# Kernel tuning notes

Hardware: AMD Instinct MI355X
Metric: run time of the kernel (lower is better)

## Reference

```python
import math
import jax, jax.numpy as jnp
from jax import lax
import numpy as np

D_MODEL = 1024
BATCH = 32
SEQ = 2048
DEPTH = 4

GRID_W = 64
CTX_LEN = 256
ROPE_THETA = 10000.0
EPS = 1e-6
NEG_INF = -1e30
Q_BLOCK = 128
D_FF = 4 * D_MODEL

MLA_HEADS = 8
MLA_NOPE = 64
MLA_ROPE = 32
MLA_V = 64
MLA_Q_RANK = 256
MLA_KV_RANK = 128
MLA_SCALE = (MLA_NOPE + MLA_ROPE) ** -0.5
DIFF_HEADS = 4
DIFF_HD = 64
DIFF_SCALE = DIFF_HD ** -0.5
GQA_HEADS = 8
GQA_KV_HEADS = 2
GQA_GROUP = GQA_HEADS // GQA_KV_HEADS
GQA_HD = 64
NA_HEADS = 8
NA_HD = 64
NA_WIN_ROWS = 8
NA_WIN_COLS = 16
NA_COL_CHUNK = 16
NA_COL_BAND = NA_COL_CHUNK + NA_WIN_COLS
HEAD_SCALE = GQA_HD ** -0.5

EVEN_SPLITS = (MLA_Q_RANK, MLA_KV_RANK, MLA_ROPE,
               DIFF_HEADS * 2 * DIFF_HD, DIFF_HEADS * 2 * DIFF_HD, DIFF_HEADS * 2 * DIFF_HD)
EVEN_IN = sum(EVEN_SPLITS)
EVEN_MIX = MLA_HEADS * MLA_V + DIFF_HEADS * 2 * DIFF_HD
ODD_SPLITS = (GQA_HEADS * GQA_HD, GQA_KV_HEADS * GQA_HD, GQA_KV_HEADS * GQA_HD,
              NA_HEADS * NA_HD, NA_HEADS * NA_HD, NA_HEADS * NA_HD)
ODD_IN = sum(ODD_SPLITS)
ODD_MIX = GQA_HEADS * GQA_HD + NA_HEADS * NA_HD


def rms_norm(x, g):
    xf = x.astype(jnp.float32)
    y = xf * lax.rsqrt(jnp.mean(xf * xf, axis=-1, keepdims=True) + EPS)
    return (y * g.astype(jnp.float32)).astype(x.dtype)


def modulate(u, shift, scale):
    return u * (1 + scale) + shift


def split_cols(p, sizes):
    return jnp.split(p, np.cumsum(sizes)[:-1].tolist(), axis=-1)


def axial_angles(seq_len, rot_dim):
    t = jnp.arange(seq_len, dtype=jnp.int32)
    row = (t // GRID_W).astype(jnp.float32)
    col = (t % GRID_W).astype(jnp.float32)
    n = rot_dim // 4
    inv = ROPE_THETA ** (-jnp.arange(n, dtype=jnp.float32) / n)
    return jnp.concatenate([row[:, None] * inv, col[:, None] * inv], axis=-1)


def apply_rope(x, ang):
    half = x.shape[-1] // 2
    shape = (1, ang.shape[0]) + (1,) * (x.ndim - 3) + (half,)
    cos = jnp.cos(ang).reshape(shape).astype(x.dtype)
    sin = jnp.sin(ang).reshape(shape).astype(x.dtype)
    x1, x2 = x[..., :half], x[..., half:]
    return jnp.concatenate([x1 * cos - x2 * sin, x2 * cos + x1 * sin], axis=-1)


def sweep_query_blocks(fn, *qs):
    b, s = qs[0].shape[:2]
    nb = s // Q_BLOCK
    blocks = tuple(jnp.moveaxis(q.reshape((b, nb, Q_BLOCK) + q.shape[2:]), 1, 0) for q in qs)
    out = lax.map(lambda a: fn(*a), blocks)
    out = jnp.moveaxis(out, 0, 1)
    return out.reshape((b, s) + out.shape[3:])


def attend_mla(q_nope, q_rope, k_nope, k_rope, v):
    s = (jnp.einsum('bqhd,bkhd->bhqk', q_nope, k_nope)
         + jnp.einsum('bqhr,bkr->bhqk', q_rope, k_rope)).astype(jnp.float32) * MLA_SCALE
    p = jax.nn.softmax(s, axis=-1).astype(v.dtype)
    return jnp.einsum('bhqk,bkhd->bqhd', p, v)


def attend_diff(q, k, v, lam):
    s = jnp.einsum('bqhmd,bkhmd->bhmqk', q, k).astype(jnp.float32) * DIFF_SCALE
    p = jax.nn.softmax(s, axis=-1)
    p = p[:, :, 0] - lam * p[:, :, 1]
    return jnp.einsum('bhqk,bkhv->bqhv', p.astype(v.dtype), v)


def attend_gqa(q, k, v):
    s = jnp.einsum('bqhgd,bkhd->bhgqk', q, k).astype(jnp.float32) * HEAD_SCALE
    p = jax.nn.softmax(s, axis=-1).astype(v.dtype)
    return jnp.einsum('bhgqk,bkhd->bqhgd', p, v)


def neighbourhood_attention(q, k, v, k_ctx, v_ctx, rpb):
    b, s, h, d = q.shape
    rows = s // GRID_W
    win_r = min(NA_WIN_ROWS, rows)
    n_chunks = GRID_W // NA_COL_CHUNK
    q_col = np.arange(GRID_W).reshape(n_chunks, NA_COL_CHUNK)
    band_start = np.clip(q_col[:, 0] - NA_WIN_COLS // 2, 0, GRID_W - NA_COL_BAND)
    key_col = band_start[:, None] + np.arange(NA_COL_BAND)
    win_start = np.clip(q_col - NA_WIN_COLS // 2, 0, GRID_W - NA_WIN_COLS)
    col_mask = ((key_col[:, None, :] >= win_start[..., None])
                & (key_col[:, None, :] < win_start[..., None] + NA_WIN_COLS))
    rel_col_idx = np.clip(key_col[:, None, :] - q_col[..., None] + NA_WIN_COLS - 1,
                          0, 2 * NA_WIN_COLS - 2)
    kg = k.reshape(b, rows, GRID_W, h, d)
    vg = v.reshape(b, rows, GRID_W, h, d)
    qg = q.reshape(b, rows, n_chunks, NA_COL_CHUNK, h, d)
    n_ctx = k_ctx.shape[1]

    def row_block(args):
        r, q_row = args
        r0 = jnp.clip(r - win_r // 2, 0, rows - win_r)
        k_band = lax.dynamic_slice_in_dim(kg, r0, win_r, axis=1)
        v_band = lax.dynamic_slice_in_dim(vg, r0, win_r, axis=1)
        k_sub = k_band[:, :, key_col]
        v_sub = v_band[:, :, key_col]
        s_loc = jnp.einsum('bjqhd,bijkhd->bhjqik', q_row, k_sub).astype(jnp.float32) * HEAD_SCALE
        rel_row = r0 + jnp.arange(win_r) - r + NA_WIN_ROWS - 1
        bias = rpb[:, rel_row[None, None, :, None], rel_col_idx[:, :, None, :]]
        s_loc = jnp.where(col_mask[:, :, None, :], s_loc + bias[None].astype(jnp.float32), NEG_INF)
        s_loc = s_loc.reshape(b, h, n_chunks, NA_COL_CHUNK, win_r * NA_COL_BAND)
        s_ctx = jnp.einsum('bjqhd,bkhd->bhjqk', q_row, k_ctx).astype(jnp.float32) * HEAD_SCALE
        p = jax.nn.softmax(jnp.concatenate([s_ctx, s_loc], axis=-1), axis=-1).astype(v.dtype)
        p_ctx = p[..., :n_ctx]
        p_loc = p[..., n_ctx:].reshape(b, h, n_chunks, NA_COL_CHUNK, win_r, NA_COL_BAND)
        return (jnp.einsum('bhjqk,bkhd->bjqhd', p_ctx, v_ctx)
                + jnp.einsum('bhjqik,bijkhd->bjqhd', p_loc, v_sub))

    out = lax.map(row_block, (jnp.arange(rows), jnp.moveaxis(qg, 1, 0)))
    return jnp.moveaxis(out, 0, 1).reshape(b, s, h, d)


def even_mixer(a_lat, a_ctx, w_in, w_out, mla_q_norm, mla_w_uq, mla_kv_norm, mla_w_ukv,
               diff_lambda, diff_subln, lam_init, ang_mla, ang_head, want_ctx):
    lp = diff_lambda.astype(jnp.float32)
    lam = jnp.exp(jnp.sum(lp[0] * lp[1])) - jnp.exp(jnp.sum(lp[2] * lp[3])) + lam_init

    def project(a, rope):
        b, t, _ = a.shape
        cq, ckv, kr, dq, dk, dv = split_cols(a @ w_in, EVEN_SPLITS)
        q = (rms_norm(cq, mla_q_norm) @ mla_w_uq).reshape(b, t, MLA_HEADS, MLA_NOPE + MLA_ROPE)
        kv = (rms_norm(ckv, mla_kv_norm) @ mla_w_ukv).reshape(b, t, MLA_HEADS, MLA_NOPE + MLA_V)
        qn, qr = q[..., :MLA_NOPE], q[..., MLA_NOPE:]
        kn, v = kv[..., :MLA_NOPE], kv[..., MLA_NOPE:]
        dq = dq.reshape(b, t, DIFF_HEADS, 2, DIFF_HD)
        dk = dk.reshape(b, t, DIFF_HEADS, 2, DIFF_HD)
        dv = dv.reshape(b, t, DIFF_HEADS, 2 * DIFF_HD)
        if rope:
            qr, kr = apply_rope(qr, ang_mla), apply_rope(kr, ang_mla)
            dq, dk = apply_rope(dq, ang_head), apply_rope(dk, ang_head)
        return qn, qr, kn, kr, v, dq, dk, dv

    def merge(o_mla, o_diff):
        b, t = o_mla.shape[:2]
        o_diff = rms_norm(o_diff, diff_subln) * (1.0 - lam_init)
        return jnp.concatenate([o_mla.reshape(b, t, -1), o_diff.reshape(b, t, -1)], axis=-1) @ w_out

    qn_c, qr_c, kn_c, kr_c, v_c, dq_c, dk_c, dv_c = project(a_ctx, False)
    qn, qr, kn, kr, v, dq, dk, dv = project(a_lat, True)
    cat = lambda u, w: jnp.concatenate([u, w], axis=1)
    kn_all, kr_all, v_all = cat(kn_c, kn), cat(kr_c, kr), cat(v_c, v)
    dk_all, dv_all = cat(dk_c, dk), cat(dv_c, dv)
    o_lat = merge(sweep_query_blocks(lambda a, b: attend_mla(a, b, kn_all, kr_all, v_all), qn, qr),
                  sweep_query_blocks(lambda a: attend_diff(a, dk_all, dv_all, lam), dq))
    o_ctx = None
    if want_ctx:
        o_ctx = merge(attend_mla(qn_c, qr_c, kn_c, kr_c, v_c), attend_diff(dq_c, dk_c, dv_c, lam))
    return o_lat, o_ctx


def odd_mixer(a_lat, a_ctx, w_in, w_out, gqa_qk_norm, na_rpb, ang_head, want_ctx):
    def project(a, rope):
        b, t, _ = a.shape
        gq, gk, gv, nq, nk, nv = split_cols(a @ w_in, ODD_SPLITS)
        gq = rms_norm(gq.reshape(b, t, GQA_KV_HEADS, GQA_GROUP, GQA_HD), gqa_qk_norm[0])
        gk = rms_norm(gk.reshape(b, t, GQA_KV_HEADS, GQA_HD), gqa_qk_norm[1])
        gv = gv.reshape(b, t, GQA_KV_HEADS, GQA_HD)
        nq = nq.reshape(b, t, NA_HEADS, NA_HD)
        nk = nk.reshape(b, t, NA_HEADS, NA_HD)
        nv = nv.reshape(b, t, NA_HEADS, NA_HD)
        if rope:
            gq, gk = apply_rope(gq, ang_head), apply_rope(gk, ang_head)
        return gq, gk, gv, nq, nk, nv

    def merge(o_gqa, o_na):
        b, t = o_gqa.shape[:2]
        return jnp.concatenate([o_gqa.reshape(b, t, -1), o_na.reshape(b, t, -1)], axis=-1) @ w_out

    gq_c, gk_c, gv_c, nq_c, nk_c, nv_c = project(a_ctx, False)
    gq, gk, gv, nq, nk, nv = project(a_lat, True)
    gk_all = jnp.concatenate([gk_c, gk], axis=1)
    gv_all = jnp.concatenate([gv_c, gv], axis=1)
    o_lat = merge(sweep_query_blocks(lambda a: attend_gqa(a, gk_all, gv_all), gq),
                  neighbourhood_attention(nq, nk, nv, nk_c, nv_c, na_rpb))
    o_ctx = None
    if want_ctx:
        o_ctx = merge(attend_gqa(gq_c, gk_c, gv_c), attend_gqa(nq_c[:, :, :, None], nk_c, nv_c))
    return o_lat, o_ctx


def channel_mixer(a, w1, w2):
    return jnp.square(jax.nn.relu(a @ w1)) @ w2


def setup_inputs(seed: int = 0) -> dict:
    key = jax.random.key(seed)
    ks = jax.random.split(key, 22)
    n_even, n_odd = (DEPTH + 1) // 2, DEPTH // 2
    f32 = jnp.float32
    nrm = lambda k, shape: jax.random.normal(k, shape, f32)
    lin = lambda k, shape, fan_in: nrm(k, shape) * fan_in ** -0.5
    gain = lambda k, shape: 1.0 + 0.02 * nrm(k, shape)
    return {
        'x': nrm(ks[0], (BATCH, SEQ, D_MODEL)),
        'c': nrm(ks[1], (BATCH, D_MODEL)),
        'ctx': nrm(ks[2], (BATCH, CTX_LEN, D_MODEL)),
        'c_ctx': nrm(ks[3], (D_MODEL,)),
        'w_ada': lin(ks[4], (DEPTH, D_MODEL, 6 * D_MODEL), D_MODEL),
        'b_ada': 0.01 * nrm(ks[5], (DEPTH, 6 * D_MODEL)),
        'norm_g': gain(ks[6], (DEPTH, 4, D_MODEL)),
        'w_ff1': lin(ks[7], (DEPTH, D_MODEL, D_FF), D_MODEL),
        'w_ff2': lin(ks[8], (DEPTH, D_FF, D_MODEL), D_FF),
        'w_in_even': lin(ks[9], (n_even, D_MODEL, EVEN_IN), D_MODEL),
        'w_out_even': lin(ks[10], (n_even, EVEN_MIX, D_MODEL), EVEN_MIX),
        'mla_q_norm': gain(ks[11], (n_even, MLA_Q_RANK)),
        'mla_w_uq': lin(ks[12], (n_even, MLA_Q_RANK, MLA_HEADS * (MLA_NOPE + MLA_ROPE)), MLA_Q_RANK),
# ... rest of the reference not shown
```

## Files before the change

### kernel.hip

```cpp
#include <hip/hip_runtime.h>
#include <hip/hip_cooperative_groups.h>
#include <cstdio>
#include <cstdint>
namespace cg = cooperative_groups;
namespace pg8 {
#define PG8_LAS __attribute__((address_space(3)))
typedef unsigned short bf16_t;
typedef short bf16x8 __attribute__((ext_vector_type(8)));
typedef float f32x4 __attribute__((ext_vector_type(4)));
typedef unsigned u32x4 __attribute__((ext_vector_type(4)));
constexpr int BM = 256, BK = 64, HALF = 128, HTB = HALF * BK * 2  , STAGE_BYTES = 8 * HTB, NXCD = 8, WGM = 8;

__host__ __device__ __forceinline__ int lds_byte(int r, int c) { const int st = (r >> 4) * 2 + (c >> 5), rr = r & 15, cc = c & 31, ob = rr * 64 + cc * 2; return st * 1024 + (ob ^ (((ob >> 9) & 1) << 5)); }
__host__ __device__ __forceinline__ void stage_rc(int b, int& R, int& C) { const int st = b / 1024, sb = b % 1024, swz = sb ^ (((sb >> 9) & 1) << 5); R = (st >> 1) * 16 + swz / 64; C = (st & 1) * 32 + (swz % 64) / 2; }
__host__ __device__ __forceinline__ int perm32(int rho) { const int n = rho >> 4, i = rho & 15; return 8 * (i >> 2) + 4 * n + (i & 3); }

struct Unit { int pm, pn; };
struct Gemm { const bf16_t* A; const bf16_t* Bt; int M, N, K, lda; };

struct StaticOrder {
    int nM, nN, nwg, G, c;
    __host__ __device__ void init(int M, int N, int G_, int c_) { nM = M / BM; nN = N / BM; nwg = nM * nN; G = G_; c = c_; }
    __host__ __device__ bool next(int i, Unit& u) const {
        const long L = (long)i * G + c; if (L >= nwg) return false;
// ... 231 lines not shown
                __syncthreads();
                const int kb = F.wave * 64 + kh * 32;
                const float* wp = wada + ((size_t)l * 1024 + half * 512 + kb) * 6144 + n0 + cg_;
                for (int kk = 0; kk < 32; kk += 4) {
                    const float w0 = wp[(size_t)(kk + 0) * 6144], w1 = wp[(size_t)(kk + 1) * 6144], w2 = wp[(size_t)(kk + 2) * 6144], w3 = wp[(size_t)(kk + 3) * 6144];
#pragma unroll
                    for (int r = 0; r < 33; ++r) { const f32x4 s = *(const LAS f32x4*)(S + r * 512 + kb + kk); acc[r] += s[0] * w0 + s[1] * w1 + s[2] * w2 + s[3] * w3; }
                }
            }
#pragma unroll
            for (int r = 0; r < 33; ++r) { acc[r] += __shfl_xor(acc[r], 32); if (kh == 0) R[(F.wave * 33 + r) * 32 + cg_] = acc[r]; }
            __syncthreads();
            for (int e = F.tid; e < 33 * 32; e += NTHR) { float s = 0.f;
#pragma unroll
                for (int w = 0; w < 8; ++w) s += R[w * 33 * 32 + e];
                const int r = e >> 5, n = n0 + (e & 31); MOD[((size_t)l * 33 + r) * 6144 + n] = s + bada[l * 6144 + n]; }
        }
        __syncthreads();
    }
    {
        LAS float* scr = (LAS float*)(F.lds + F.wave * 16384);
        const int gw = F.vcu * NWAVES + F.wave, NGW = F.G * NWAVES;
        constexpr int I_INE = 16 * 61, I_INO = 16 * 72, I_OUT = 16 * 32, I_FF1 = 16 * 128, I_FF2 = 64 * 32, I_UQ = 4 * 24, I_UKV = 2 * 32, I_Z = 96;
        constexpr int PER_E = I_INE + I_OUT + I_FF1 + I_FF2 + I_UQ + I_UKV + I_Z, PER_O = I_INO + I_OUT + I_FF1 + I_FF2;
        constexpr int NIT = 2 * (PER_E + PER_O);
        for (int it = gw; it < NIT; it += NGW) {
            int pr = it / (PER_E + PER_O), r = it % (PER_E + PER_O);
            const bool odd = r >= PER_E; if (odd) r -= PER_E;
            const int L = 2 * pr + (odd ? 1 : 0);
            unsigned char* wl = F.ws + WS_WT + (size_t)L * WL_STRIDE;
            const float* W; int K, N; size_t wo; const float* ks = nullptr; float sc = 1.f; bool zero = false;
            if (!odd) {
                if (r < I_INE) { W = args.in[9] + (size_t)pr * 1024 * 1952; K = 1024; N = 1952; wo = WL_IN; }
                else if ((r -= I_INE) < I_OUT) { W = args.in[10] + (size_t)pr * 1024 * 1024; K = 1024; N = 1024; wo = WL_OUT; }
                else if ((r -= I_OUT) < I_FF1) { W = args.in[7] + (size_t)L * 1024 * 4096; K = 1024; N = 4096; wo = WL_FF1; }
                else if ((r -= I_FF1) < I_FF2) { W = args.in[8] + (size_t)L * 4096 * 1024; K = 4096; N = 1024; wo = WL_FF2; }
                else if ((r -= I_FF2) < I_UQ) { W = args.in[12] + (size_t)pr * 256 * 768; K = 256; N = 768; wo = WL_UQ; ks = args.in[11] + pr * 256; sc = MLA_SC * LOG2E; }
                else if ((r -= I_UQ) < I_UKV) { W = args.in[14] + (size_t)pr * 128 * 1024; K = 128; N = 1024; wo = WL_UKV; ks = args.in[13] + pr * 128; }
                else { r -= I_UKV; zero = true; W = nullptr; K = 0; N = 0; wo = WL_IN; }
            } else {
                if (r < I_INO) { W = args.in[17] + (size_t)pr * 1024 * 2304; K = 1024; N = 2304; wo = WL_IN; }
                else if ((r -= I_INO) < I_OUT) { W = args.in[18] + (size_t)pr * 1024 * 1024; K = 1024; N = 1024; wo = WL_OUT; }
                else if ((r -= I_OUT) < I_FF1) { W = args.in[7] + (size_t)L * 1024 * 4096; K = 1024; N = 4096; wo = WL_FF1; }
                else { r -= I_FF1; W = args.in[8] + (size_t)L * 4096 * 1024; K = 4096; N = 1024; wo = WL_FF2; }
            }
            if (zero) { bf16* z = (bf16*)(wl + WL_IN) + (size_t)(1952 + r) * 1024; u32x4 zz = {0u, 0u, 0u, 0u}; *(u32x4*)(z + F.lane * 8) = zz; *(u32x4*)(z + 512 + F.lane * 8) = zz; }
            else transpose_item(W, K, N, (bf16*)(wl + wo), scr, r, F.lane, ks, sc);
        }
    }
}

struct RowPassP { const float* hin_lat; const float* hin_ctx; float* hout_lat; float* hout_ctx; bf16* AF; const float* g_post; const float* g_pre;
                  const float* mod_post; const float* mod_pre; int gate_chunk, shift_chunk, scale_chunk; int has_f, write_h, write_a, skip_ctx; };
__device__ __forceinline__ void phase_rowpass(const Ctx& F, const RowPassP p) {
    const int gw = F.vcu * NWAVES + F.wave, NGW = F.G * NWAVES;
    for (int r = gw; r < MROWS; r += NGW) {
        const int b = r / RPB, j = r - b * RPB; const bool isc = j < CTXL;
        if (isc && p.skip_ctx) continue;
        const int mrow = isc ? 32 : b;
        const float* hin = isc ? p.hin_ctx + (size_t)(b * CTXL + j) * DM : p.hin_lat + (size_t)(b * SEQ + j - CTXL) * DM;
        float h[16];
#pragma unroll
        for (int jj = 0; jj < 2; ++jj) { const f32x4 a = *(const f32x4*)(hin + jj * 512 + F.lane * 8), c = *(const f32x4*)(hin + jj * 512 + F.lane * 8 + 4);
#pragma unroll
            for (int e = 0; e < 4; ++e) { h[jj * 8 + e] = a[e]; h[jj * 8 + 4 + e] = c[e]; } }
        bf16* afrow = p.AF + (size_t)r * DM;
        if (p.has_f) {
            float f[16]; float ss = 0.f;
#pragma unroll
            for (int jj = 0; jj < 2; ++jj) { const bf16x8 v = *(const bf16x8*)(afrow + jj * 512 + F.lane * 8);
#pragma unroll
                for (int e = 0; e < 8; ++e) { f[jj * 8 + e] = bf2f((unsigned short)v[e]); ss += f[jj * 8 + e] * f[jj * 8 + e]; } }
            ss = wave_sum(ss); const float rs = rsqrtf(ss * (1.f / DM) + EPSN);
            const float* gate = p.mod_post + (size_t)mrow * 6144 + p.gate_chunk * 1024;
#pragma unroll
            for (int jj = 0; jj < 2; ++jj)
#pragma unroll
                for (int q = 0; q < 2; ++q) { const int c0 = jj * 512 + F.lane * 8 + q * 4; const f32x4 gp = *(const f32x4*)(p.g_post + c0), gt = *(const f32x4*)(gate + c0);
#pragma unroll
                    for (int e = 0; e < 4; ++e) h[jj * 8 + q * 4 + e] += gt[e] * (f[jj * 8 + q * 4 + e] * rs * gp[e]); }
        }
        if (p.write_h) {
            float* hout = isc ? p.hout_ctx + (size_t)(b * CTXL + j) * DM : p.hout_lat + (size_t)(b * SEQ + j - CTXL) * DM;
#pragma unroll
            for (int jj = 0; jj < 2; ++jj) { f32x4 a, c;
#pragma unroll
                for (int e = 0; e < 4; ++e) { a[e] = h[jj * 8 + e]; c[e] = h[jj * 8 + 4 + e]; }
                *(f32x4*)(hout + jj * 512 + F.lane * 8) = a; *(f32x4*)(hout + jj * 512 + F.lane * 8 + 4) = c; }
        }
        if (p.write_a) {
            float ss = 0.f;
#pragma unroll
            for (int e = 0; e < 16; ++e) ss += h[e] * h[e];
            ss = wave_sum(ss); const float rs = rsqrtf(ss * (1.f / DM) + EPSN);
            const float* sh = p.mod_pre + (size_t)mrow * 6144 + p.shift_chunk * 1024; const float* sc = p.mod_pre + (size_t)mrow * 6144 + p.scale_chunk * 1024;
#pragma unroll
            for (int jj = 0; jj < 2; ++jj) { float o[8];
#pragma unroll
                for (int q = 0; q < 2; ++q) { const int c0 = jj * 512 + F.lane * 8 + q * 4; const f32x4 gp = *(const f32x4*)(p.g_pre + c0), s1 = *(const f32x4*)(sh + c0), s2 = *(const f32x4*)(sc + c0);
#pragma unroll
                    for (int e = 0; e < 4; ++e) o[q * 4 + e] = (h[jj * 8 + q * 4 + e] * rs * gp[e]) * (1.f + s2[e]) + s1[e]; }
                u32x4 w; w.x = pk2(o[0], o[1]); w.y = pk2(o[2], o[3]); w.z = pk2(o[4], o[5]); w.w = pk2(o[6], o[7]);
                *(u32x4*)(afrow + jj * 512 + F.lane * 8) = w; }
        }
    }
}

__device__ __forceinline__ void rope_cs(int j, int i, int nfreq, float& cs, float& sn) {
    if (j < CTXL) { cs = 1.f; sn = 0.f; return; }
    const int t = j - CTXL; const int fi = (i < nfreq) ? i : i - nfreq; const float pos = (i < nfreq) ? (float)(t >> 6) : (float)(t & 63);
    const float ang = pos * exp2f(-(float)fi * (LOG2_THETA / (float)nfreq));
    cs = __cosf(ang); sn = __sinf(ang);
}
__device__ __forceinline__ void phase_prep_even(const Ctx& F) {
    bf16* P = (bf16*)(F.ws + WS_P); bf16* CQN = (bf16*)(F.ws + WS_AF); bf16* CKVN = (bf16*)(F.ws + WS_AF + 36 * MiB);
    const int gw = F.vcu * NWAVES + F.wave, NGW = F.G * NWAVES; const int lane = F.lane;
    for (int r = gw; r < MROWS; r += NGW) {
        const int j = r % RPB; bf16* pr = P + (size_t)r * PE;
        {
            const u32x2 v = *(const u32x2*)(pr + 4 * lane); const float a0 = bf2f(v.x & 0xffff), a1 = bf2f(v.x >> 16), a2 = bf2f(v.y & 0xffff), a3 = bf2f(v.y >> 16);
            const float ss = wave_sum(a0 * a0 + a1 * a1 + a2 * a2 + a3 * a3); const float rs = rsqrtf(ss * (1.f / 256.f) + EPSN);
            u32x2 o; o.x = pk2(a0 * rs, a1 * rs); o.y = pk2(a2 * rs, a3 * rs); *(u32x2*)(CQN + (size_t)r * 256 + 4 * lane) = o;
        }
        {
            const unsigned v = *(const unsigned*)(pr + E_CKV + 2 * lane); const float a0 = bf2f(v & 0xffff), a1 = bf2f(v >> 16);
            const float ss = wave_sum(a0 * a0 + a1 * a1); const float rs = rsqrtf(ss * (1.f / 128.f) + EPSN);
            *(unsigned*)(CKVN + (size_t)r * 128 + 2 * lane) = pk2(a0 * rs, a1 * rs);
        }
        if (lane < 16 && j >= CTXL) {
            float cs, sn; rope_cs(j, lane, 8, cs, sn);
            const float x1 = bf2f(pr[E_KR + lane]), x2 = bf2f(pr[E_KR + 16 + lane]);
            pr[E_KR + lane] = f2bf(x1 * cs - x2 * sn); pr[E_KR + 16 + lane] = f2bf(x2 * cs + x1 * sn);
        }
        {
            float cs, sn; rope_cs(j, lane & 31, 16, cs, sn);
#pragma unroll
            for (int jj = 0; jj < 4; ++jj) { const int v = (lane >> 5) + 2 * jj; bf16* q = pr + E_DQ + v * 64 + (lane & 31); bf16* k = pr + E_DK + v * 64 + (lane & 31);
                const float q1 = bf2f(q[0]), q2 = bf2f(q[32]), k1 = bf2f(k[0]), k2 = bf2f(k[32]);
                q[0] = f2bf((q1 * cs - q2 * sn) * (HD_SC * LOG2E)); q[32] = f2bf((q2 * cs + q1 * sn) * (HD_SC * LOG2E));
                if (j >= CTXL) { k[0] = f2bf(k1 * cs - k2 * sn); k[32] = f2bf(k2 * cs + k1 * sn); } }
        }
    }
}
__device__ __forceinline__ void phase_prep_odd(const Ctx& F, const float* qkn  ) {
    bf16* P = (bf16*)(F.ws + WS_P);
    const int gw = F.vcu * NWAVES + F.wave, NGW = F.G * NWAVES; const int lane = F.lane, i = lane & 31;
    const float gq1 = qkn[i], gq2 = qkn[32 + i], gk1 = qkn[64 + i], gk2 = qkn[96 + i];
    for (int r = gw; r < MROWS; r += NGW) {
        const int j = r % RPB; bf16* pr = P + (size_t)r * PO;
        float cs, sn; rope_cs(j, i, 16, cs, sn);
#pragma unroll
        for (int jj = 0; jj < 4; ++jj) { const int hh = (lane >> 5) + 2 * jj; bf16* q = pr + hh * 64 + i;
            const float x1 = bf2f(q[0]), x2 = bf2f(q[32]); const float rs = rsqrtf(half_sum(x1 * x1 + x2 * x2) * (1.f / 64.f) + EPSN);
            const float y1 = x1 * rs * gq1, y2 = x2 * rs * gq2;
            q[0] = f2bf((y1 * cs - y2 * sn) * (HD_SC * LOG2E)); q[32] = f2bf((y2 * cs + y1 * sn) * (HD_SC * LOG2E)); }
        {   const int hh = lane >> 5; bf16* k = pr + O_GK + hh * 64 + i;
// ... 5 lines not shown
            for (int e = 0; e < 8; ++e) o[e] = bf2f((unsigned short)v[e]) * (HD_SC * LOG2E);
            u32x4 w; w.x = pk2(o[0], o[1]); w.y = pk2(o[2], o[3]); w.z = pk2(o[4], o[5]); w.w = pk2(o[6], o[7]); *(u32x4*)(pr + O_NQ + 8 * lane) = w; }
    }
}

struct AttnP {
    const bf16* q; int qpitch; const bf16* ka; int kapitch; const bf16* kb; int kbpitch; const bf16* v; int vpitch; bf16* o; int opitch;
    int nA, tB0, nB;
    int rope_t0;
    int mode;
    float lam, post; const float* subln;
    int na_row0;
};
__device__ __forceinline__ int crow(int r, int hi) { return (r & 3) + 8 * (r >> 2) + 4 * hi; }

template <int DQK, int DV, bool NA>
__device__ __forceinline__ void attn_unit(const AttnP& a, LAS unsigned char* lds, const LAS float* biasT, int tid) {
    constexpr int KP = DQK * 2 + 16, KBYTES = 64 * KP, VBYTES = 64 * DV * 2, BUF = KBYTES + VBYTES;
    constexpr int KCH = DQK / 8, NKC = 64 * KCH, VCH = DV / 8, NVC = 64 * VCH, KN = (NKC + NTHR - 1) / NTHR, VN = NVC / NTHR, ND = DQK / 16, NDB = DV / 32;
    const int lane = tid & 63, wave = __builtin_amdgcn_readfirstlane(tid >> 6), r32 = lane & 31, hi = lane >> 5;
    bf16x8 qf[ND];
    { const bf16* qrow = a.q + (size_t)(wave * 32 + r32) * a.qpitch + hi * 8;
#pragma unroll
      for (int d0 = 0; d0 < ND; ++d0) qf[d0] = *(const bf16x8*)(qrow + d0 * 16); }
    if constexpr (DQK == 96) {
        if (a.rope_t0 >= 0) {
            const int t = a.rope_t0 + wave * 32 + r32; const float pos = hi ? (float)(t & 63) : (float)(t >> 6);
#pragma unroll
            for (int e = 0; e < 8; ++e) { const float ang = pos * exp2f(-(float)e * (LOG2_THETA / 8.f)); const float cs = __cosf(ang), sn = __sinf(ang);
                const float x1 = bf2f((unsigned short)qf[4][e]), x2 = bf2f((unsigned short)qf[5][e]);
                qf[4][e] = (short)f2bf(x1 * cs - x2 * sn); qf[5][e] = (short)f2bf(x2 * cs + x1 * sn); }
        }
    }
    const bf16* ksrc[KN]; int kdst[KN]; size_t kstep[KN];
#pragma unroll
    for (int i = 0; i < KN; ++i) { const int c = tid + i * NTHR; const int row = c / KCH, ch = c - row * KCH;
        if (DQK == 96 && ch >= 8) { ksrc[i] = a.kb + (size_t)row * a.kbpitch + (ch - 8) * 8; kstep[i] = (size_t)64 * a.kbpitch; }
        else { ksrc[i] = a.ka + (size_t)row * a.kapitch + ch * 8; kstep[i] = (size_t)64 * a.kapitch; }
        kdst[i] = row * KP + ch * 16; }
    const bf16* vsrc[VN]; int vdst[VN];
#pragma unroll
    for (int i = 0; i < VN; ++i) { const int c = tid + i * NTHR; const int row = c / VCH, ch = c - row * VCH;
        vsrc[i] = a.v + (size_t)row * a.vpitch + ch * 8; vdst[i] = KBYTES + ((row >> 3) * NDB + (ch >> 2)) * 512 + (row & 7) * 64 + (ch & 3) * 16; }
    const size_t vstep = (size_t)64 * a.vpitch;
    const int ntile = a.nA + a.nB;
    u32x4 kreg[KN], vreg[VN];
#define ATT_TILE(i_) ((i_) < a.nA ? (i_) : a.tB0 + ((i_) - a.nA))
#define ATT_LOAD(tt_) do { _Pragma("unroll") for (int i_ = 0; i_ < KN; ++i_) if (KN * NTHR == NKC || tid + i_ * NTHR < NKC) kreg[i_] = *(const u32x4*)(ksrc[i_] + (size_t)(tt_) * kstep[i_]); \
        _Pragma("unroll") for (int i_ = 0; i_ < VN; ++i_) vreg[i_] = *(const u32x4*)(vsrc[i_] + (size_t)(tt_) * vstep); } while (0)
#define ATT_STORE(buf_) do { _Pragma("unroll") for (int i_ = 0; i_ < KN; ++i_) if (KN * NTHR == NKC || tid + i_ * NTHR < NKC) *(LAS u32x4*)(lds + (buf_) * BUF + kdst[i_]) = kreg[i_]; \
        _Pragma("unroll") for (int i_ = 0; i_ < VN; ++i_) *(LAS u32x4*)(lds + (buf_) * BUF + vdst[i_]) = vreg[i_]; } while (0)
    ATT_LOAD(ATT_TILE(0)); ATT_STORE(0);
    __syncthreads();
    float mrun = -1e30f, lrun = 0.f;
    f32x16 o[NDB];
#pragma unroll
    for (int d = 0; d < NDB; ++d) o[d] = f32x16{};
    const int koff = r32 * KP + hi * 16;
    const int voff = KBYTES + (4 * hi + ((lane & 15) >> 2)) * 64 + ((lane >> 4) & 1) * 32 + (lane & 3) * 8;
    int na_rq = 0, na_r0 = 0, na_c = 0, na_ws = 0;
    if constexpr (NA) { na_rq = a.na_row0 + (wave >> 1); na_r0 = min(max(na_rq - 4, 0), 24); na_c = 32 * (wave & 1) + r32; na_ws = min(max(na_c - 8, 0), 48); }
    for (int it = 0; it < ntile; ++it) {
        const int buf = it & 1; const int tt = ATT_TILE(it);
        if (it + 1 < ntile) { const int tn = ATT_TILE(it + 1); ATT_LOAD(tn); }
        bool active = true; int rowoff = 0; bool local = false;
        if constexpr (NA) { if (tt >= 4) { const int kr = tt - 4; local = true; active = (kr >= na_r0) && (kr < na_r0 + 8); rowoff = (kr - na_rq + 7) * 32; } }
        if (active) {
            LAS unsigned char* kb_ = lds + buf * BUF;
            f32x16 p0 = f32x16{}, p1 = f32x16{};
#pragma unroll
            for (int d0 = 0; d0 < ND; ++d0) {
                const bf16x8 k0 = *(const LAS bf16x8*)(kb_ + koff + d0 * 32), k1 = *(const LAS bf16x8*)(kb_ + koff + 32 * KP + d0 * 32);
                p0 = __builtin_amdgcn_mfma_f32_32x32x16_bf16(k0, qf[d0], p0, 0, 0, 0);
                p1 = __builtin_amdgcn_mfma_f32_32x32x16_bf16(k1, qf[d0], p1, 0, 0, 0);
            }
            if constexpr (NA) {
                if (local) {
#pragma unroll
                    for (int r = 0; r < 16; ++r) {
                        const int kc0 = crow(r, hi), kc1 = 32 + kc0;
                        const int i0 = min(max(kc0 - na_c + 15, 0), 30), i1 = min(max(kc1 - na_c + 15, 0), 30);
                        const float b0 = biasT[rowoff + i0], b1 = biasT[rowoff + i1];
                        p0[r] = (kc0 >= na_ws && kc0 < na_ws + 16) ? p0[r] + b0 : -INFINITY;
                        p1[r] = (kc1 >= na_ws && kc1 < na_ws + 16) ? p1[r] + b1 : -INFINITY;
                    }
                }
            }
            float mx = fmaxf(p0[0], p1[0]);
#pragma unroll
            for (int r = 1; r < 16; ++r) mx = fmaxf(mx, fmaxf(p0[r], p1[r]));
            mx = fmaxf(mx, __shfl_xor(mx, 32));
            const float mnew = fmaxf(mrun, mx); const float alpha = exp2f(mrun - mnew); mrun = mnew;
            float rsum = 0.f;
#pragma unroll
            for (int r = 0; r < 16; ++r) { p0[r] = exp2f(p0[r] - mnew); p1[r] = exp2f(p1[r] - mnew); rsum += p0[r] + p1[r]; }
            lrun = lrun * alpha + rsum;
#pragma unroll
            for (int d = 0; d < NDB; ++d)
#pragma unroll
                for (int r = 0; r < 16; ++r) o[d][r] *= alpha;
            bf16x8 pw[4];
#pragma unroll
            for (int ks = 0; ks < 4; ++ks) { u32x4 w;
                if (ks < 2) { const int b = 8 * (ks & 1); w.x = pk2(p0[b], p0[b + 1]); w.y = pk2(p0[b + 2], p0[b + 3]); w.z = pk2(p0[b + 4], p0[b + 5]); w.w = pk2(p0[b + 6], p0[b + 7]); }
                else { const int b = 8 * (ks & 1); w.x = pk2(p1[b], p1[b + 1]); w.y = pk2(p1[b + 2], p1[b + 3]); w.z = pk2(p1[b + 4], p1[b + 5]); w.w = pk2(p1[b + 6], p1[b + 7]); }
                pw[ks] = __builtin_bit_cast(bf16x8, w); }
#pragma unroll
            for (int ks = 0; ks < 4; ++ks)
#pragma unroll
                for (int d = 0; d < NDB; ++d) {
                    const LAS unsigned char* vp = kb_ + voff + ((2 * ks) * NDB + d) * 512;
                    const s16x4 lo = __builtin_bit_cast(s16x4, __builtin_amdgcn_ds_read_tr16_b64_v4i16((LAS s16x4*)vp));
                    const s16x4 h4 = __builtin_bit_cast(s16x4, __builtin_amdgcn_ds_read_tr16_b64_v4i16((LAS s16x4*)(vp + NDB * 512)));
                    const bf16x8 vf = {lo[0], lo[1], lo[2], lo[3], h4[0], h4[1], h4[2], h4[3]};
                    o[d] = __builtin_amdgcn_mfma_f32_32x32x16_bf16(vf, pw[ks], o[d], 0, 0, 0);
                }
        }
        if (it + 1 < ntile) ATT_STORE(buf ^ 1);
        __syncthreads();
    }
#undef ATT_TILE
#undef ATT_LOAD
#undef ATT_STORE
    lrun += __shfl_xor(lrun, 32);
    const float inv = 1.f / lrun;
    bf16* orow = a.o + (size_t)(wave * 32 + r32) * a.opitch + 4 * hi;
    if (a.mode == 2) {
        float ss = 0.f;
#pragma unroll
        for (int d = 0; d < NDB; ++d)
#pragma unroll
            for (int g = 0; g < 4; ++g) { const u32x2 w = *(const u32x2*)(orow + 32 * d + 8 * g);
                const float o1[4] = {bf2f(w.x & 0xffff), bf2f(w.x >> 16), bf2f(w.y & 0xffff), bf2f(w.y >> 16)};
#pragma unroll
                for (int e = 0; e < 4; ++e) { const float dl = o1[e] - a.lam * (o[d][4 * g + e] * inv); o[d][4 * g + e] = dl; ss += dl * dl; } }
        ss += __shfl_xor(ss, 32);
        const float rs = rsqrtf(ss * (1.f / (float)DV) + EPSN) * a.post;
#pragma unroll
        for (int d = 0; d < NDB; ++d)
#pragma unroll
            for (int g = 0; g < 4; ++g) { const f32x4 sl = *(const f32x4*)(a.subln + 32 * d + 8 * g + 4 * hi);
                u32x2 w; w.x = pk2(o[d][4 * g] * rs * sl[0], o[d][4 * g + 1] * rs * sl[1]); w.y = pk2(o[d][4 * g + 2] * rs * sl[2], o[d][4 * g + 3] * rs * sl[3]);
                *(u32x2*)(orow + 32 * d + 8 * g) = w; }
    } else {
#pragma unroll
        for (int d = 0; d < NDB; ++d)
#pragma unroll
            for (int g = 0; g < 4; ++g) { u32x2 w; w.x = pk2(o[d][4 * g] * inv, o[d][4 * g + 1] * inv); w.y = pk2(o[d][4 * g + 2] * inv, o[d][4 * g + 3] * inv);
                *(u32x2*)(orow + 32 * d + 8 * g) = w; }
    }
}

__device__ __forceinline__ void phase_attn_even(const Ctx& F, const Args& args, int L, bool want_ctx) {
// ... 15 lines not shown
            const size_t base = (size_t)b * RPB;
            a.qpitch = PE; a.kapitch = PE; a.vpitch = PE; a.opitch = DM;
            a.v = P + base * PE + E_DV + h * 128; a.o = O + (size_t)row0 * DM + 512 + h * 128;
            for (int m = 0; m < 2; ++m) {
                a.q = P + (size_t)row0 * PE + E_DQ + h * 128 + m * 64; a.ka = P + base * PE + E_DK + h * 128 + m * 64; a.mode = 1 + m;
                attn_unit<64, 128, false>(a, F.lds, nullptr, F.tid);
            }
        } else {
            int b, h, row0;
            if (cls == 1) { const int bh = uu >> 3, qb = uu & 7; b = bh >> 3; h = bh & 7; row0 = b * RPB + CTXL + 256 * qb; a.nA = 36; a.rope_t0 = 256 * qb; }
            else { b = uu >> 3; h = uu & 7; row0 = b * RPB; a.nA = 4; }
            const size_t base = (size_t)b * RPB;
            a.q = QM + (size_t)row0 * 768 + h * 96; a.qpitch = 768; a.ka = KVM + base * 1024 + h * 128; a.kapitch = 1024; a.kb = P + base * PE + E_KR; a.kbpitch = PE;
            a.v = KVM + base * 1024 + h * 128 + 64; a.vpitch = 1024; a.o = O + (size_t)row0 * DM + h * 64; a.opitch = DM;
            attn_unit<96, 64, false>(a, F.lds, nullptr, F.tid);
        }
    }
}
__device__ __forceinline__ void phase_attn_odd(const Ctx& F, const Args& args, int L, bool want_ctx) {
    const bf16* P = (const bf16*)(F.ws + WS_P); bf16* O = (bf16*)(F.ws + WS_O);
    const int pr = L >> 1;
    const float* rpb = args.in[20] + (size_t)pr * 8 * 15 * 31;
    LAS float* biasT = (LAS float*)(F.lds + 65536);
    const int n0 = 2048, n1 = 2048, n2 = want_ctx ? 256 : 0, n3 = want_ctx ? 256 : 0, ntot = n0 + n1 + n2 + n3;
    for (int u = F.vcu; u < ntot; u += F.G) {
        AttnP a; a.kb = nullptr; a.kbpitch = 0; a.tB0 = 0; a.nB = 0; a.rope_t0 = -1; a.mode = 0; a.lam = 0.f; a.post = 1.f; a.subln = nullptr; a.na_row0 = 0;
        a.qpitch = PO; a.kapitch = PO; a.vpitch = PO; a.opitch = DM;
        int cls, uu = u;
        if (uu < n0) cls = 0; else if ((uu -= n0) < n1) cls = 1; else if ((uu -= n1) < n2) cls = 2; else { uu -= n2; cls = 3; }
        int b, h, row0, qb = 0;
        if (cls < 2) { const int bh = uu >> 3; qb = uu & 7; b = bh >> 3; h = bh & 7; row0 = b * RPB + CTXL + 256 * qb; }
        else { b = uu >> 3; h = uu & 7; row0 = b * RPB; }
        const size_t base = (size_t)b * RPB;
        if (cls == 0 || cls == 2) {
            a.q = P + (size_t)row0 * PO + h * 64; a.ka = P + base * PO + O_GK + (h >> 2) * 64; a.v = P + base * PO + O_GV + (h >> 2) * 64; a.o = O + (size_t)row0 * DM + h * 64;
            a.nA = (cls == 0) ? 36 : 4;
            attn_unit<64, 64, false>(a, F.lds, nullptr, F.tid);
        } else {
            a.q = P + (size_t)row0 * PO + O_NQ + h * 64; a.ka = P + base * PO + O_NK + h * 64; a.v = P + base * PO + O_NV + h * 64; a.o = O + (size_t)row0 * DM + 512 + h * 64;
            a.nA = 4;
            if (cls == 1) {
                const int rlo = 4 * qb, rmin = min(max(rlo - 4, 0), 24), rmax = min(max(rlo + 3 - 4, 0), 24) + 7;
                a.tB0 = 4 + rmin; a.nB = rmax - rmin + 1; a.na_row0 = rlo;
                for (int e = F.tid; e < 15 * 32; e += NTHR) { const int rr = e >> 5, cc = e & 31; biasT[e] = (cc < 31) ? rpb[(h * 15 + rr) * 31 + cc] * LOG2E : 0.f; }
                attn_unit<64, 64, true>(a, F.lds, biasT, F.tid);
            } else {
                attn_unit<64, 64, false>(a, F.lds, nullptr, F.tid);
            }
        }
    }
}

constexpr int N_PHASES = 2 + 9 * DEPTH;
#ifndef EN_PRO
#define EN_PRO 1
#endif
#ifndef EN_ROW
#define EN_ROW 1
#endif
#ifndef EN_PREP
#define EN_PREP 1
#endif
#ifndef EN_AE
#define EN_AE 1
#endif
#ifndef EN_AO
#define EN_AO 1
#endif
#ifndef EN_GEMM
#define EN_GEMM 1
#endif
__global__ void __launch_bounds__(NTHR, 2) fwd_kernel(Args args) {
    extern __shared__ __attribute__((aligned(16))) unsigned char lds_raw[];
    cg::grid_group grid = cg::this_grid();
    Ctx F;
    F.lds = (LAS unsigned char*)lds_raw;
    F.G = gridDim.x; { const int bx = blockIdx.x; F.vcu = (F.G % 8 == 0) ? (bx % 8) * (F.G / 8) + bx / 8 : bx; }
    F.out = args.out; F.ws = args.ws;
    const int lo = args.ph_lo, hi = args.ph_hi;
    for (int ph = lo; ph < hi; ++ph) {
        { int t_ = threadIdx.x; asm volatile("" : "+v"(t_)); F.tid = t_; F.lane = t_ & 63; F.wave = __builtin_amdgcn_readfirstlane(t_ >> 6); }
        float* MOD = (float*)(F.ws + WS_MOD); float* HC = (float*)(F.ws + WS_HC); bf16* AF = (bf16*)(F.ws + WS_AF);
        const float* normg = args.in[6];
        const int L = (ph < 2) ? 0 : (ph - 2) / 9, k = (ph < 2) ? -1 : (ph - 2) % 9;
        const bool even = (L & 1) == 0, want_ctx = L < DEPTH - 1;
        unsigned char* wl = F.ws + WS_WT + (size_t)L * WL_STRIDE;
        if (ph == 0) { if (EN_PRO) phase_prologue_a(F, args); }
        else if (ph == 1 || k == 5 || k == 8) {
            const float* modL = MOD + (size_t)L * 33 * 6144;
            RowPassP p;
            p.AF = AF; p.hout_lat = F.out; p.hout_ctx = HC;
            if (ph == 1) { p.hin_lat = args.in[0]; p.hin_ctx = args.in[2]; p.g_post = normg; p.g_pre = normg; p.mod_post = MOD; p.mod_pre = MOD;
                p.gate_chunk = 0; p.shift_chunk = 0; p.scale_chunk = 1; p.has_f = 0; p.write_h = 0; p.write_a = 1; p.skip_ctx = 0; }
            else if (k == 5) { p.hin_lat = (L == 0) ? args.in[0] : F.out; p.hin_ctx = (L == 0) ? args.in[2] : HC; p.g_post = normg + (L * 4 + 1) * DM; p.g_pre = normg + (L * 4 + 2) * DM;
                p.mod_post = modL; p.mod_pre = modL; p.gate_chunk = 2; p.shift_chunk = 3; p.scale_chunk = 4; p.has_f = 1; p.write_h = 1; p.write_a = 1; p.skip_ctx = 0; }
            else { const int Ln = (L + 1 < DEPTH) ? L + 1 : L;
                p.hin_lat = F.out; p.hin_ctx = HC; p.g_post = normg + (L * 4 + 3) * DM; p.g_pre = normg + (Ln * 4 + 0) * DM; p.mod_post = modL; p.mod_pre = MOD + (size_t)Ln * 33 * 6144;
                p.gate_chunk = 5; p.shift_chunk = 0; p.scale_chunk = 1; p.has_f = 1; p.write_h = 1; p.write_a = want_ctx ? 1 : 0; p.skip_ctx = want_ctx ? 0 : 1; }
            if (EN_ROW) phase_rowpass(F, p);
        }
        else if (k == 1) { if (EN_PREP) { if (even) phase_prep_even(F); else phase_prep_odd(F, args.in[19] + (L >> 1) * 128); } }
        else if (k == 3) { if (even) { if (EN_AE) phase_attn_even(F, args, L, want_ctx); } else { if (EN_AO) phase_attn_odd(F, args, L, want_ctx); } }
        else {
            const int ng = (k == 2) ? (even ? 2 : 0) : 1;
            for (int gi = 0; gi < ng; ++gi) {
                pg8::Gemm g; pg8::EpiStore E; E.act = 0;
                g.M = MROWS;
                if (k == 0) { g.A = AF; g.Bt = (const bf16*)(wl + WL_IN); g.N = even ? PE : PO; g.K = DM; g.lda = DM; E.O = (bf16*)(F.ws + WS_P); E.ldc = g.N; }
                else if (k == 2) {
                    if (gi == 0) { g.A = AF; g.Bt = (const bf16*)(wl + WL_UQ); g.N = 768; g.K = 256; g.lda = 256; E.O = (bf16*)(F.ws + WS_QM); E.ldc = 768; }
                    else { g.A = (const bf16*)(F.ws + WS_AF + 36 * MiB); g.Bt = (const bf16*)(wl + WL_UKV); g.N = 1024; g.K = 128; g.lda = 128; E.O = (bf16*)(F.ws + WS_KVM); E.ldc = 1024; } }
                else if (k == 4) { g.A = (const bf16*)(F.ws + WS_O); g.Bt = (const bf16*)(wl + WL_OUT); g.N = DM; g.K = DM; g.lda = DM; E.O = AF; E.ldc = DM; }
                else if (k == 6) { g.A = AF; g.Bt = (const bf16*)(wl + WL_FF1); g.N = DFF; g.K = DM; g.lda = DM; E.O = (bf16*)(F.ws + WS_H); E.ldc = DFF; E.act = 1; }
                else { g.A = (const bf16*)(F.ws + WS_H); g.Bt = (const bf16*)(wl + WL_FF2); g.N = DM; g.K = DFF; g.lda = DFF; E.O = AF; E.ldc = DM; }
                pg8::StaticOrder S; S.init(MROWS, g.N, F.G, (int)blockIdx.x);
                if (EN_GEMM) pg8::gemm_phase<pg8::EpiStore, pg8::StaticOrder, true, true>(F.lds, g, S, E);
            }
        }
        if (ph + 1 < hi) grid.sync();
    }
}

#ifndef SINGLE_LAUNCH
#define SINGLE_LAUNCH 1
#endif
extern "C" void kernel_launch(void* const* d_in, const int* in_sizes, int n_in, void* d_out, int out_size, void* d_ws, size_t ws_size, hipStream_t stream) {
    static int grid = 0;
    if (grid == 0) {
        if (n_in != 21 || out_size != NB * SEQ * DM || ws_size < WS_END) { fprintf(stderr, "kernel_launch: unexpected problem (n_in %d, out %d, ws %zu)\n", n_in, out_size, ws_size); grid = -1; return; }
        int dev = 0, cus = 0, per_cu = 0;
        hipGetDevice(&dev); hipDeviceGetAttribute(&cus, hipDeviceAttributeMultiprocessorCount, dev);
        hipFuncSetAttribute((const void*)fwd_kernel, hipFuncAttributeMaxDynamicSharedMemorySize, LDS_BYTES);
        hipOccupancyMaxActiveBlocksPerMultiprocessor(&per_cu, (const void*)fwd_kernel, NTHR, LDS_BYTES);
        if (per_cu < 1) per_cu = 1;
        grid = cus;
        (void)hipGetLastError();
    }
    if (grid < 0) return;
    Args a{};
    for (int i = 0; i < 21; ++i) a.in[i] = (const float*)d_in[i];
    a.out = (float*)d_out; a.ws = (unsigned char*)d_ws;
#if SINGLE_LAUNCH
    a.ph_lo = 0; a.ph_hi = N_PHASES;
    void* kargs[] = {&a};
    hipError_t e = hipLaunchCooperativeKernel((const void*)fwd_kernel, dim3(grid), dim3(NTHR), kargs, LDS_BYTES, stream);
    if (e != hipSuccess) fprintf(stderr, "cooperative launch failed: %s (grid %d)\n", hipGetErrorString(e), grid);
#else
    for (int ph = 0; ph < N_PHASES; ++ph) {
        if (ph >= 2) { const int L = (ph - 2) / 9, k = (ph - 2) % 9; if (k == 2 && (L & 1)) continue; }
        a.ph_lo = ph; a.ph_hi = ph + 1;
        hipLaunchKernelGGL(fwd_kernel, dim3(grid), dim3(NTHR), LDS_BYTES, stream, a);
    }
#endif
}
```

Baseline: 15.05 ms.

## Use lazy softmax rescaling, contiguous prefetched rowpass, and repeat-phase probe knobs

The attention inner loop now skips the online-softmax rescale unless the running max grows by more than a threshold, and for 64-wide value heads it folds the max subtraction into the initial accumulator value. It also uses the raw hardware exp2 and splits the max and sum reductions into independent chains. The rowpass phase now gives each wave a contiguous block of rows, prefetches the next row, and caches the norm gains and modulation vectors in registers. REP_ATTN and REP_GEMM macros (default 1) are added so phases can be repeated for timing; the threshold trick risks larger intermediate exponentials.

```diff
diff --git a/kernel.hip b/kernel.hip
--- a/kernel.hip
+++ b/kernel.hip
@@ -307,33 +307,55 @@
 
 struct RowPassP { const float* hin_lat; const float* hin_ctx; float* hout_lat; float* hout_ctx; bf16* AF; const float* g_post; const float* g_pre;
                   const float* mod_post; const float* mod_pre; int gate_chunk, shift_chunk, scale_chunk; int has_f, write_h, write_a, skip_ctx; };
+__device__ __forceinline__ const float* rp_hin(const RowPassP& p, int r) { const int b = r / RPB, j = r - b * RPB; return (j < CTXL) ? p.hin_ctx + (size_t)(b * CTXL + j) * DM : p.hin_lat + (size_t)(b * SEQ + j - CTXL) * DM; }
 __device__ __forceinline__ void phase_rowpass(const Ctx& F, const RowPassP p) {
-    const int gw = F.vcu * NWAVES + F.wave, NGW = F.G * NWAVES;
-    for (int r = gw; r < MROWS; r += NGW) {
+    const int gw = F.vcu * NWAVES + F.wave, NGW = F.G * NWAVES; const int chunk = (MROWS + NGW - 1) / NGW;
+    const int r0 = gw * chunk, r1 = min(r0 + chunk, MROWS);
+    if (r0 >= r1) return;
+    const int c0 = F.lane * 8;
+    float gpo[16], gpr[16], gt[16], sh[16], sc[16];
+#pragma unroll
+    for (int jj = 0; jj < 2; ++jj)
+#pragma unroll
+        for (int q = 0; q < 2; ++q) { const f32x4 a = *(const f32x4*)(p.g_post + jj * 512 + c0 + q * 4), b = *(const f32x4*)(p.g_pre + jj * 512 + c0 + q * 4);
+#pragma unroll
+            for (int e = 0; e < 4; ++e) { gpo[jj * 8 + q * 4 + e] = a[e]; gpr[jj * 8 + q * 4 + e] = b[e]; gt[jj * 8 + q * 4 + e] = 0.f; sh[jj * 8 + q * 4 + e] = 0.f; sc[jj * 8 + q * 4 + e] = 0.f; } }
+    int cur_mrow = -1;
+    f32x4 hn[4]; bf16x8 fn[2];
+    { const float* hin = rp_hin(p, r0);
+#pragma unroll
+      for (int jj = 0; jj < 2; ++jj) { hn[jj * 2] = *(const f32x4*)(hin + jj * 512 + c0); hn[jj * 2 + 1] = *(const f32x4*)(hin + jj * 512 + c0 + 4); fn[jj] = *(const bf16x8*)(p.AF + (size_t)r0 * DM + jj * 512 + c0); } }
+    for (int r = r0; r < r1; ++r) {
+        float h[16]; bf16x8 fc[2];
+#pragma unroll
+        for (int jj = 0; jj < 2; ++jj) {
+#pragma unroll
+            for (int e = 0; e < 4; ++e) { h[jj * 8 + e] = hn[jj * 2][e]; h[jj * 8 + 4 + e] = hn[jj * 2 + 1][e]; }
+            fc[jj] = fn[jj]; }
+        if (r + 1 < r1) { const float* hin = rp_hin(p, r + 1);
+#pragma unroll
+            for (int jj = 0; jj < 2; ++jj) { hn[jj * 2] = *(const f32x4*)(hin + jj * 512 + c0); hn[jj * 2 + 1] = *(const f32x4*)(hin + jj * 512 + c0 + 4); fn[jj] = *(const bf16x8*)(p.AF + (size_t)(r + 1) * DM + jj * 512 + c0); } }
         const int b = r / RPB, j = r - b * RPB; const bool isc = j < CTXL;
         if (isc && p.skip_ctx) continue;
         const int mrow = isc ? 32 : b;
-        const float* hin = isc ? p.hin_ctx + (size_t)(b * CTXL + j) * DM : p.hin_lat + (size_t)(b * SEQ + j - CTXL) * DM;
-        float h[16];
-#pragma unroll
-        for (int jj = 0; jj < 2; ++jj) { const f32x4 a = *(const f32x4*)(hin + jj * 512 + F.lane * 8), c = *(const f32x4*)(hin + jj * 512 + F.lane * 8 + 4);
-#pragma unroll
-            for (int e = 0; e < 4; ++e) { h[jj * 8 + e] = a[e]; h[jj * 8 + 4 + e] = c[e]; } }
+        if (mrow != cur_mrow) { cur_mrow = mrow;
+            const float* gp = p.mod_post + (size_t)mrow * 6144 + p.gate_chunk * 1024; const float* sp = p.mod_pre + (size_t)mrow * 6144 + p.shift_chunk * 1024; const float* cp = p.mod_pre + (size_t)mrow * 6144 + p.scale_chunk * 1024;
+#pragma unroll
+            for (int jj = 0; jj < 2; ++jj)
+#pragma unroll
+                for (int q = 0; q < 2; ++q) { const f32x4 a = *(const f32x4*)(gp + jj * 512 + c0 + q * 4), s1 = *(const f32x4*)(sp + jj * 512 + c0 + q * 4), s2 = *(const f32x4*)(cp + jj * 512 + c0 + q * 4);
+#pragma unroll
+                    for (int e = 0; e < 4; ++e) { gt[jj * 8 + q * 4 + e] = a[e]; sh[jj * 8 + q * 4 + e] = s1[e]; sc[jj * 8 + q * 4 + e] = 1.f + s2[e]; } } }
         bf16* afrow = p.AF + (size_t)r * DM;
         if (p.has_f) {
             float f[16]; float ss = 0.f;
 #pragma unroll
-            for (int jj = 0; jj < 2; ++jj) { const bf16x8 v = *(const bf16x8*)(afrow + jj * 512 + F.lane * 8);
-#pragma unroll
-                for (int e = 0; e < 8; ++e) { f[jj * 8 + e] = bf2f((unsigned short)v[e]); ss += f[jj * 8 + e] * f[jj * 8 + e]; } }
+            for (int jj = 0; jj < 2; ++jj)
+#pragma unroll
+                for (int e = 0; e < 8; ++e) { f[jj * 8 + e] = bf2f((unsigned short)fc[jj][e]); ss += f[jj * 8 + e] * f[jj * 8 + e]; }
             ss = wave_sum(ss); const float rs = rsqrtf(ss * (1.f / DM) + EPSN);
-            const float* gate = p.mod_post + (size_t)mrow * 6144 + p.gate_chunk * 1024;
-#pragma unroll
-            for (int jj = 0; jj < 2; ++jj)
-#pragma unroll
-                for (int q = 0; q < 2; ++q) { const int c0 = jj * 512 + F.lane * 8 + q * 4; const f32x4 gp = *(const f32x4*)(p.g_post + c0), gt = *(const f32x4*)(gate + c0);
-#pragma unroll
-                    for (int e = 0; e < 4; ++e) h[jj * 8 + q * 4 + e] += gt[e] * (f[jj * 8 + q * 4 + e] * rs * gp[e]); }
+#pragma unroll
+            for (int e = 0; e < 16; ++e) h[e] += gt[e] * (f[e] * rs * gpo[e]);
         }
         if (p.write_h) {
             float* hout = isc ? p.hout_ctx + (size_t)(b * CTXL + j) * DM : p.hout_lat + (size_t)(b * SEQ + j - CTXL) * DM;
@@ -341,22 +363,19 @@
             for (int jj = 0; jj < 2; ++jj) { f32x4 a, c;
 #pragma unroll
                 for (int e = 0; e < 4; ++e) { a[e] = h[jj * 8 + e]; c[e] = h[jj * 8 + 4 + e]; }
-                *(f32x4*)(hout + jj * 512 + F.lane * 8) = a; *(f32x4*)(hout + jj * 512 + F.lane * 8 + 4) = c; }
+                *(f32x4*)(hout + jj * 512 + c0) = a; *(f32x4*)(hout + jj * 512 + c0 + 4) = c; }
         }
         if (p.write_a) {
             float ss = 0.f;
 #pragma unroll
             for (int e = 0; e < 16; ++e) ss += h[e] * h[e];
             ss = wave_sum(ss); const float rs = rsqrtf(ss * (1.f / DM) + EPSN);
-            const float* sh = p.mod_pre + (size_t)mrow * 6144 + p.shift_chunk * 1024; const float* sc = p.mod_pre + (size_t)mrow * 6144 + p.scale_chunk * 1024;
 #pragma unroll
             for (int jj = 0; jj < 2; ++jj) { float o[8];
 #pragma unroll
-                for (int q = 0; q < 2; ++q) { const int c0 = jj * 512 + F.lane * 8 + q * 4; const f32x4 gp = *(const f32x4*)(p.g_pre + c0), s1 = *(const f32x4*)(sh + c0), s2 = *(const f32x4*)(sc + c0);
-#pragma unroll
-                    for (int e = 0; e < 4; ++e) o[q * 4 + e] = (h[jj * 8 + q * 4 + e] * rs * gp[e]) * (1.f + s2[e]) + s1[e]; }
+                for (int e = 0; e < 8; ++e) o[e] = (h[jj * 8 + e] * rs * gpr[jj * 8 + e]) * sc[jj * 8 + e] + sh[jj * 8 + e];
                 u32x4 w; w.x = pk2(o[0], o[1]); w.y = pk2(o[2], o[3]); w.z = pk2(o[4], o[5]); w.w = pk2(o[6], o[7]);
-                *(u32x4*)(afrow + jj * 512 + F.lane * 8) = w; }
+                *(u32x4*)(afrow + jj * 512 + c0) = w; }
         }
     }
 }
@@ -468,7 +487,10 @@
         _Pragma("unroll") for (int i_ = 0; i_ < VN; ++i_) *(LAS u32x4*)(lds + (buf_) * BUF + vdst[i_]) = vreg[i_]; } while (0)
     ATT_LOAD(ATT_TILE(0)); ATT_STORE(0);
     __syncthreads();
-    float mrun = -1e30f, lrun = 0.f;
+    constexpr float THR = 8.f;
+    constexpr bool NEGM = (DV == 64);
+    float mrun = 0.f, lrun = 0.f;
+    f32x16 negm = f32x16{};
     f32x16 o[NDB];
 #pragma unroll
     for (int d = 0; d < NDB; ++d) o[d] = f32x16{};
@@ -483,7 +505,8 @@
         if constexpr (NA) { if (tt >= 4) { const int kr = tt - 4; local = true; active = (kr >= na_r0) && (kr < na_r0 + 8); rowoff = (kr - na_rq + 7) * 32; } }
         if (active) {
             LAS unsigned char* kb_ = lds + buf * BUF;
-            f32x16 p0 = f32x16{}, p1 = f32x16{};
+            f32x16 p0, p1;
+            if constexpr (NEGM) { p0 = negm; p1 = negm; } else { p0 = f32x16{}; p1 = f32x16{}; }
 #pragma unroll
             for (int d0 = 0; d0 < ND; ++d0) {
                 const bf16x8 k0 = *(const LAS bf16x8*)(kb_ + koff + d0 * 32), k1 = *(const LAS bf16x8*)(kb_ + koff + 32 * KP + d0 * 32);
@@ -502,19 +525,35 @@
                     }
                 }
             }
-            float mx = fmaxf(p0[0], p1[0]);
-#pragma unroll
-            for (int r = 1; r < 16; ++r) mx = fmaxf(mx, fmaxf(p0[r], p1[r]));
+            float mxa = fmaxf(fmaxf(p0[0], p0[1]), p1[0]), mxb = fmaxf(fmaxf(p0[2], p0[3]), p1[1]);
+            mxa = fmaxf(fmaxf(mxa, p1[2]), p1[3]);
+#pragma unroll
+            for (int r = 4; r < 16; r += 4) { mxa = fmaxf(fmaxf(mxa, p0[r]), p0[r + 1]); mxb = fmaxf(fmaxf(mxb, p0[r + 2]), p0[r + 3]); mxa = fmaxf(fmaxf(mxa, p1[r]), p1[r + 1]); mxb = fmaxf(fmaxf(mxb, p1[r + 2]), p1[r + 3]); }
+            float mx = fmaxf(mxa, mxb);
             mx = fmaxf(mx, __shfl_xor(mx, 32));
-            const float mnew = fmaxf(mrun, mx); const float alpha = exp2f(mrun - mnew); mrun = mnew;
-            float rsum = 0.f;
-#pragma unroll
-            for (int r = 0; r < 16; ++r) { p0[r] = exp2f(p0[r] - mnew); p1[r] = exp2f(p1[r] - mnew); rsum += p0[r] + p1[r]; }
-            lrun = lrun * alpha + rsum;
-#pragma unroll
-            for (int d = 0; d < NDB; ++d)
-#pragma unroll
-                for (int r = 0; r < 16; ++r) o[d][r] *= alpha;
+            if constexpr (!NEGM) mx -= mrun;
+            if (it == 0 || __any(mx > THR)) {
+                const float dl = (it == 0) ? mx : fmaxf(mx, 0.f);
+                mrun += dl;
+                const float alpha = __builtin_amdgcn_exp2f(-dl);
+                lrun *= alpha;
+#pragma unroll
+                for (int d = 0; d < NDB; ++d)
+#pragma unroll
+                    for (int r = 0; r < 16; ++r) o[d][r] *= alpha;
+                if constexpr (NEGM) {
+#pragma unroll
+                    for (int r = 0; r < 16; ++r) { p0[r] -= dl; p1[r] -= dl; negm[r] = -mrun; }
+                }
+            }
+            float rs0 = 0.f, rs1 = 0.f, rs2 = 0.f, rs3 = 0.f;
+#pragma unroll
+            for (int r = 0; r < 16; r += 2) {
+                if constexpr (NEGM) { p0[r] = __builtin_amdgcn_exp2f(p0[r]); p0[r + 1] = __builtin_amdgcn_exp2f(p0[r + 1]); p1[r] = __builtin_amdgcn_exp2f(p1[r]); p1[r + 1] = __builtin_amdgcn_exp2f(p1[r + 1]); }
+                else { p0[r] = __builtin_amdgcn_exp2f(p0[r] - mrun); p0[r + 1] = __builtin_amdgcn_exp2f(p0[r + 1] - mrun); p1[r] = __builtin_amdgcn_exp2f(p1[r] - mrun); p1[r + 1] = __builtin_amdgcn_exp2f(p1[r + 1] - mrun); }
+                rs0 += p0[r]; rs1 += p0[r + 1]; rs2 += p1[r]; rs3 += p1[r + 1];
+            }
+            lrun += (rs0 + rs1) + (rs2 + rs3);
             bf16x8 pw[4];
 #pragma unroll
             for (int ks = 0; ks < 4; ++ks) { u32x4 w;
@@ -636,6 +675,12 @@
 }
 
 constexpr int N_PHASES = 2 + 9 * DEPTH;
+#ifndef REP_ATTN
+#define REP_ATTN 1
+#endif
+#ifndef REP_GEMM
+#define REP_GEMM 1
+#endif
 #ifndef EN_PRO
 #define EN_PRO 1
 #endif
@@ -684,10 +729,10 @@
             if (EN_ROW) phase_rowpass(F, p);
         }
         else if (k == 1) { if (EN_PREP) { if (even) phase_prep_even(F); else phase_prep_odd(F, args.in[19] + (L >> 1) * 128); } }
-        else if (k == 3) { if (even) { if (EN_AE) phase_attn_even(F, args, L, want_ctx); } else { if (EN_AO) phase_attn_odd(F, args, L, want_ctx); } }
+        else if (k == 3) { for (int rep_ = 0; rep_ < REP_ATTN; ++rep_) { if (even) { if (EN_AE) phase_attn_even(F, args, L, want_ctx); } else { if (EN_AO) phase_attn_odd(F, args, L, want_ctx); } } }
         else {
             const int ng = (k == 2) ? (even ? 2 : 0) : 1;
-            for (int gi = 0; gi < ng; ++gi) {
+            for (int gi_ = 0; gi_ < ng * REP_GEMM; ++gi_) { const int gi = gi_ % ng;
                 pg8::Gemm g; pg8::EpiStore E; E.act = 0;
                 g.M = MROWS;
                 if (k == 0) { g.A = AF; g.Bt = (const bf16*)(wl + WL_IN); g.N = even ? PE : PO; g.K = DM; g.lda = DM; E.O = (bf16*)(F.ws + WS_P); E.ldc = g.N; }
```

Measured after the change: 13.18 ms. 12.4% less time.
